# Optimization experiments

Hardware: AMD Instinct MI355X
Metric: run time of the kernel (lower is better)

The kernel has to match this reference:

```python
import math
import jax
import jax.numpy as jnp
from jax import lax
import numpy as np

D_MODEL = 1024
BATCH = 8
SEQ = 8192
DEPTH = 2

HEAD_DIM = 64
MIX_HALF = D_MODEL // 2
GLA_HEADS = MIX_HALF // HEAD_DIM
FOX_HEADS = MIX_HALF // HEAD_DIM
GLA_RANK = 16
GLA_TAU = 16.0
GLA_CHUNK = 64
FOX_BLOCK = 128
S5_GROUP_WIDTH = 16
S5_GROUPS = MIX_HALF // S5_GROUP_WIDTH
S5_STATE = 64
S5_CHUNK = 128
SGU_GROUPS = 8
SGU_GROUP_WIDTH = MIX_HALF // SGU_GROUPS
SGU_CHUNK = 128
D_FF = 4 * D_MODEL
N_EVEN = (DEPTH + 1) // 2
N_ODD = DEPTH // 2
EPS = 1e-6
EVEN_SIZES = (MIX_HALF, MIX_HALF, MIX_HALF, MIX_HALF, GLA_RANK, MIX_HALF, MIX_HALF, MIX_HALF, FOX_HEADS)
EVEN_SPLITS = tuple(int(v) for v in np.cumsum(EVEN_SIZES)[:-1])
EVEN_WIDTH = int(sum(EVEN_SIZES))
ODD_WIDTH = 3 * MIX_HALF


def _rms(x):
    x = x.astype(jnp.float32)
    return x * lax.rsqrt(jnp.mean(x * x, axis=-1, keepdims=True) + EPS)


def _gla(q, k, v, log_a):
    B, S, H, Dh = q.shape
    n = S // GLA_CHUNK

    def chunks(t):
        return t.astype(jnp.float32).reshape(B, n, GLA_CHUNK, H, Dh).transpose(1, 0, 3, 2, 4)

    q = q.astype(jnp.float32) * (Dh ** -0.5)
    mask = jnp.tril(jnp.ones((GLA_CHUNK, GLA_CHUNK), dtype=bool))

    def step(state, inp):
        qc, kc, vc, lc = inp
        bc = jnp.cumsum(lc, axis=2)
        o_inter = jnp.einsum('bhtk,bhkv->bhtv', qc * jnp.exp(bc), state)
        diff = bc[:, :, :, None, :] - bc[:, :, None, :, :]
        decay = jnp.exp(jnp.where(mask[:, :, None], diff, -jnp.inf))
        scores = jnp.einsum('bhtk,bhtsk,bhsk->bhts', qc, decay, kc)
        o = o_inter + jnp.einsum('bhts,bhsv->bhtv', scores, vc)
        b_last = bc[:, :, -1:, :]
        state = (jnp.exp(b_last[:, :, 0, :])[..., None] * state
                 + jnp.einsum('bhsk,bhsv->bhkv', kc * jnp.exp(b_last - bc), vc))
        return state, o

    state0 = jnp.zeros((B, H, Dh, Dh), jnp.float32)
    _, o = lax.scan(step, state0, (chunks(q), chunks(k), chunks(v), chunks(log_a)))
    return o.transpose(1, 0, 3, 2, 4).reshape(B, S, H, Dh)


def _fox(q, k, v, f_logit, q_gain, k_gain):
    B, S, H, Dh = q.shape
    q = (_rms(q) * q_gain).transpose(0, 2, 1, 3)
    k = (_rms(k) * k_gain).transpose(0, 2, 1, 3)
    v = v.astype(jnp.float32).transpose(0, 2, 1, 3)
    cum = jnp.cumsum(jax.nn.log_sigmoid(f_logit.astype(jnp.float32)), axis=1).transpose(0, 2, 1)
    nb = S // FOX_BLOCK
    qb = q.reshape(B, H, nb, FOX_BLOCK, Dh).transpose(2, 0, 1, 3, 4)
    cb = cum.reshape(B, H, nb, FOX_BLOCK).transpose(2, 0, 1, 3)
    pos = jnp.arange(S, dtype=jnp.int32)
    pb = pos.reshape(nb, FOX_BLOCK)
    scale = Dh ** -0.5

    def block(args):
        qi, ci, pi = args
        logits = (jnp.einsum('bhqd,bhkd->bhqk', qi, k) * scale
                  + ci[..., None] - cum[:, :, None, :])
        logits = jnp.where(pi[:, None] >= pos[None, :], logits, -jnp.inf)
        return jnp.einsum('bhqk,bhkd->bhqd', jax.nn.softmax(logits, axis=-1), v)

    out = lax.map(block, (qb, cb, pb))
    return out.transpose(1, 0, 3, 2, 4).reshape(B, S, H, Dh)


def _ssm_combine(e1, e2):
    a1r, a1i, b1r, b1i = e1
    a2r, a2i, b2r, b2i = e2
    return (a2r * a1r - a2i * a1i,
            a2r * a1i + a2i * a1r,
            a2r * b1r - a2i * b1i + b2r,
            a2r * b1i + a2i * b1r + b2i)


def _s5(u, lam_re, lam_im, log_dt, b_re, b_im, c_re, c_im, d_skip):
    B, S, _ = u.shape
    f32 = jnp.float32
    lam_re, lam_im, b_re, b_im, c_re, c_im, d_skip = (
        t.astype(f32) for t in (lam_re, lam_im, b_re, b_im, c_re, c_im, d_skip))
    dt = jnp.exp(log_dt.astype(f32))[:, None]
    mag = jnp.exp(lam_re * dt)
    ang = lam_im * dt
    abar_re = mag * jnp.cos(ang)
    abar_im = mag * jnp.sin(ang)
    den = lam_re * lam_re + lam_im * lam_im
    coef_re = ((abar_re - 1.0) * lam_re + abar_im * lam_im) / den
    coef_im = (abar_im * lam_re - (abar_re - 1.0) * lam_im) / den
    bbar_re = coef_re[..., None] * b_re - coef_im[..., None] * b_im
    bbar_im = coef_re[..., None] * b_im + coef_im[..., None] * b_re
    n = S // S5_CHUNK
    uc = u.astype(f32).reshape(B, n, S5_CHUNK, S5_GROUPS, S5_GROUP_WIDTH).transpose(1, 0, 2, 3, 4)

    def step(carry, u_chunk):
        x_re0, x_im0 = carry
        bu_re = jnp.einsum('bcgi,gpi->bcgp', u_chunk, bbar_re)
        bu_im = jnp.einsum('bcgi,gpi->bcgp', u_chunk, bbar_im)
        a_re = jnp.broadcast_to(abar_re, bu_re.shape)
        a_im = jnp.broadcast_to(abar_im, bu_re.shape)
        acc_re, acc_im, x_re, x_im = lax.associative_scan(
            _ssm_combine, (a_re, a_im, bu_re, bu_im), axis=1)
        x_re = x_re + acc_re * x_re0[:, None] - acc_im * x_im0[:, None]
        x_im = x_im + acc_re * x_im0[:, None] + acc_im * x_re0[:, None]
        y = (jnp.einsum('bcgp,gip->bcgi', x_re, c_re)
             - jnp.einsum('bcgp,gip->bcgi', x_im, c_im)
             + d_skip * u_chunk)
        return (x_re[:, -1], x_im[:, -1]), y

    zeros = jnp.zeros((B, S5_GROUPS, S5_STATE), f32)
    _, y = lax.scan(step, (zeros, zeros), uc)
    return y.transpose(1, 0, 2, 3, 4).reshape(B, S, MIX_HALF)


def _sgu(z, ln_gain, ln_bias, w_s, b_s):
    B, S, _ = z.shape
    z = jax.nn.gelu(z.astype(jnp.float32))
    u, v = z[..., :MIX_HALF], z[..., MIX_HALF:]
    mu = jnp.mean(v, axis=-1, keepdims=True)
    var = jnp.mean(jnp.square(v - mu), axis=-1, keepdims=True)
    v = (v - mu) * lax.rsqrt(var + EPS) * ln_gain + ln_bias
    n = S // SGU_CHUNK
    v = v.reshape(B, n, SGU_CHUNK, SGU_GROUPS, SGU_GROUP_WIDTH)
    mask = jnp.tril(jnp.ones((SGU_CHUNK, SGU_CHUNK), dtype=bool))
    w = jnp.where(mask[None], w_s.astype(jnp.float32), 0.0)
    mixed = jnp.einsum('gts,bnsgc->bntgc', w, v) + b_s.astype(jnp.float32).T[None, None, :, :, None]
    return u * mixed.reshape(B, S, MIX_HALF)


def _even_mixer(h, w_in, w_out, w_lr, b_lr, gla_gain, b_f, q_gain, k_gain):
    B, S, _ = h.shape
    proj = jnp.einsum('bsd,de->bse', h, w_in)
    gq, gk, gv, gg, glr, fq, fk, fv, ff = jnp.split(proj, EVEN_SPLITS, axis=-1)

    def heads(t):
        return t.reshape(B, S, -1, HEAD_DIM)

    log_a = jax.nn.log_sigmoid((jnp.einsum('bsr,re->bse', glr, w_lr) + b_lr).astype(jnp.float32)) / GLA_TAU
    o_gla = _gla(heads(gq), heads(gk), heads(gv), heads(log_a))
    o_gla = _rms(o_gla) * gla_gain * jax.nn.silu(heads(gg).astype(jnp.float32))
    o_fox = _fox(heads(fq), heads(fk), heads(fv), ff + b_f, q_gain, k_gain)
    mixed = jnp.concatenate([o_gla.reshape(B, S, -1), o_fox.reshape(B, S, -1)], axis=-1)
    return jnp.einsum('bse,ed->bsd', mixed.astype(h.dtype), w_out)


def _odd_mixer(h, w_in, w_out, lam_re, lam_im, log_dt, b_re, b_im, c_re, c_im, d_skip,
               w_glu, b_glu, ln_gain, ln_bias, w_s, b_s):
    proj = jnp.einsum('bsd,de->bse', h, w_in)
    s5_in, sgu_z = proj[..., :MIX_HALF], proj[..., MIX_HALF:]
    y = jax.nn.gelu(_s5(s5_in, lam_re, lam_im, log_dt, b_re, b_im, c_re, c_im, d_skip))
    y = y * jax.nn.sigmoid(jnp.einsum('bse,ef->bsf', y, w_glu.astype(jnp.float32)) + b_glu)
    y_sgu = _sgu(sgu_z, ln_gain, ln_bias, w_s, b_s)
    mixed = jnp.concatenate([y, y_sgu], axis=-1)
    return jnp.einsum('bse,ed->bsd', mixed.astype(h.dtype), w_out)


def setup_inputs(seed: int = 0) -> dict:
    key = jax.random.key(seed)
    ks = jax.random.split(key, 30)
    f32 = jnp.float32

    def nrm(k, shape, scale):
        return jax.random.normal(k, shape, f32) * scale

    n_idx = jnp.arange(S5_STATE, dtype=f32)
    return {
        "x": nrm(ks[0], (BATCH, SEQ, D_MODEL), 1.0),
        "c": nrm(ks[1], (BATCH, D_MODEL), 1.0),
        "ada_w": nrm(ks[2], (DEPTH, D_MODEL, 6 * D_MODEL), D_MODEL ** -0.5),
        "ada_b": nrm(ks[3], (DEPTH, 6 * D_MODEL), 0.01),
        "even_w_in": nrm(ks[4], (N_EVEN, D_MODEL, EVEN_WIDTH), D_MODEL ** -0.5),
        "even_w_out": nrm(ks[5], (N_EVEN, D_MODEL, D_MODEL), D_MODEL ** -0.5),
        "gla_w_lr": nrm(ks[6], (N_EVEN, GLA_RANK, MIX_HALF), GLA_RANK ** -0.5),
        "gla_b_lr": nrm(ks[7], (N_EVEN, MIX_HALF), 0.01),
        "gla_gain": 1.0 + nrm(ks[8], (N_EVEN, GLA_HEADS, HEAD_DIM), 0.01),
        "fox_b_f": nrm(ks[9], (N_EVEN, FOX_HEADS), 0.01),
        "fox_q_gain": 1.0 + nrm(ks[10], (N_EVEN, FOX_HEADS, HEAD_DIM), 0.01),
        "fox_k_gain": 1.0 + nrm(ks[11], (N_EVEN, FOX_HEADS, HEAD_DIM), 0.01),
        "odd_w_in": nrm(ks[12], (N_ODD, D_MODEL, ODD_WIDTH), D_MODEL ** -0.5),
        "odd_w_out": nrm(ks[13], (N_ODD, D_MODEL, D_MODEL), D_MODEL ** -0.5),
        "s5_lam_re": -0.5 + nrm(ks[14], (N_ODD, S5_GROUPS, S5_STATE), 0.01),
        "s5_lam_im": jnp.pi * n_idx + nrm(ks[15], (N_ODD, S5_GROUPS, S5_STATE), 0.01),
        "s5_log_dt": jax.random.uniform(ks[16], (N_ODD, S5_GROUPS), f32,
                                        minval=math.log(1e-3), maxval=math.log(1e-1)),
        "s5_b_re": nrm(ks[17], (N_ODD, S5_GROUPS, S5_STATE, S5_GROUP_WIDTH), (2 * S5_GROUP_WIDTH) ** -0.5),
        "s5_b_im": nrm(ks[18], (N_ODD, S5_GROUPS, S5_STATE, S5_GROUP_WIDTH), (2 * S5_GROUP_WIDTH) ** -0.5),
        "s5_c_re": nrm(ks[19], (N_ODD, S5_GROUPS, S5_GROUP_WIDTH, S5_STATE), (2 * S5_STATE) ** -0.5),
        "s5_c_im": nrm(ks[20], (N_ODD, S5_GROUPS, S5_GROUP_WIDTH, S5_STATE), (2 * S5_STATE) ** -0.5),
        "s5_d": nrm(ks[21], (N_ODD, S5_GROUPS, S5_GROUP_WIDTH), 1.0),
        "s5_w_glu": nrm(ks[22], (N_ODD, MIX_HALF, MIX_HALF), MIX_HALF ** -0.5),
        "s5_b_glu": nrm(ks[23], (N_ODD, MIX_HALF), 0.01),
        "sgu_ln_gain": 1.0 + nrm(ks[24], (N_ODD, MIX_HALF), 0.01),
        "sgu_ln_bias": nrm(ks[25], (N_ODD, MIX_HALF), 0.01),
        "sgu_w_s": nrm(ks[26], (N_ODD, SGU_GROUPS, SGU_CHUNK, SGU_CHUNK), SGU_CHUNK ** -0.5),
        "sgu_b_s": 1.0 + nrm(ks[27], (N_ODD, SGU_GROUPS, SGU_CHUNK), 0.01),
        "mlp_w1": nrm(ks[28], (DEPTH, D_MODEL, D_FF), D_MODEL ** -0.5),
        "mlp_w2": nrm(ks[29], (DEPTH, D_FF, D_MODEL), D_FF ** -0.5),
    }


def reference(x, c, ada_w, ada_b, even_w_in, even_w_out, gla_w_lr, gla_b_lr, gla_gain,
              fox_b_f, fox_q_gain, fox_k_gain, odd_w_in, odd_w_out, s5_lam_re, s5_lam_im,
# ... rest of the reference not shown
```

## Files before the change

### kernel.hip

```cpp
#include <hip/hip_runtime.h>
#include <hip/hip_cooperative_groups.h>
#include <cstdio>
namespace cg = cooperative_groups;

#define LAS __attribute__((address_space(3)))
#define GAS __attribute__((address_space(1)))
typedef unsigned short bf16_t;
typedef short bf16x8 __attribute__((ext_vector_type(8)));
typedef short bf16x4 __attribute__((ext_vector_type(4)));
typedef float f32x4 __attribute__((ext_vector_type(4)));
typedef float f32x2 __attribute__((ext_vector_type(2)));
typedef unsigned u32x4 __attribute__((ext_vector_type(4)));
typedef unsigned u32x2 __attribute__((ext_vector_type(2)));

constexpr int T = 65536, SEQ = 8192, D = 1024, FFD = 4096;
constexpr int LD0 = 3840, LD1 = 1536;
constexpr int C_GQ = 0, C_GK = 512, C_GV = 1024, C_GG = 1536, C_FQ = 2048, C_FK = 2560, C_FV = 3072, C_LR = 3584, C_FF = 3600;
constexpr float EPS = 1e-6f;
constexpr size_t MiB = 1u << 20;
constexpr size_t WS_CTL = 0, WS_WIN0 = 2 * MiB, WS_WOUT0 = 10 * MiB, WS_W1_0 = 12 * MiB, WS_W2_0 = 20 * MiB, WS_WIN1 = 28 * MiB, WS_WOUT1 = 31 * MiB,
                 WS_WGLU = 33 * MiB, WS_W1_1 = 34 * MiB, WS_W2_1 = 42 * MiB, WS_WSB = 50 * MiB, WS_MOD = 51 * MiB, WS_S5P = 52 * MiB, WS_CUM = 53 * MiB,
                 WS_H = 64 * MiB, WS_MIX = 192 * MiB, WS_BIG = 320 * MiB, WS_WB0 = 832 * MiB, WS_WB1 = 896 * MiB, WS_WB2 = 920 * MiB, WS_END = 984 * MiB;
constexpr size_t WS_PRM = 56 * MiB, WS_ROWSS = 57 * MiB  , WS_SHW = 61 * MiB  , WS_YS5 = WS_BIG + 256 * MiB;
constexpr int PR_WLR = 0, PR_BLR = 8192, PR_GGAIN = 8704, PR_BF = 9216, PR_QG = 9280, PR_KG = 9792, PR_S5D = 10304, PR_BGLU = 10816, PR_LNG = 11328, PR_LNB = 11840, PR_BS = 12352;
constexpr size_t S5_ABAR = 0, S5_BB = 16384, S5_CM = 16384 + 131072;
constexpr int LDS_BYTES = 147456;
constexpr int NT = 512;

struct Args { const float* in[30]; float* out; unsigned char* ws; };

typedef __bf16 bf16x2_t __attribute__((ext_vector_type(2)));
__device__ __forceinline__ unsigned pkbf(float lo, float hi) { f32x2 v = {lo, hi}; bf16x2_t b = __builtin_convertvector(v, bf16x2_t); return __builtin_bit_cast(unsigned, b); }
__device__ __forceinline__ float bflo(unsigned w) { return __uint_as_float(w << 16); }
__device__ __forceinline__ float bfhi(unsigned w) { return __uint_as_float(w & 0xffff0000u); }
__device__ __forceinline__ void unpack8(u32x4 w, float* f) { f[0] = bflo(w.x); f[1] = bfhi(w.x); f[2] = bflo(w.y); f[3] = bfhi(w.y); f[4] = bflo(w.z); f[5] = bfhi(w.z); f[6] = bflo(w.w); f[7] = bfhi(w.w); }
__device__ __forceinline__ float sigmoidf_(float x) { return 1.0f / (1.0f + __expf(-x)); }
__device__ __forceinline__ float siluf_(float x) { return x * sigmoidf_(x); }
__device__ __forceinline__ float gelu_tanh(float x) { const float u = 1.5957691216057308f * (x + 0.044715f * x * x * x); return x * sigmoidf_(u); }
__device__ __forceinline__ float logsig(float x) { return fminf(x, 0.f) - __logf(1.0f + __expf(-fabsf(x))); }
__device__ __forceinline__ int otid() { int t = threadIdx.x; asm volatile("" : "+v"(t)); return t; }
#define LDS_WAIT() asm volatile("s_waitcnt lgkmcnt(0)" ::: "memory")
#define BAR_LDS() do { asm volatile("s_waitcnt lgkmcnt(0)" ::: "memory"); __builtin_amdgcn_s_barrier(); asm volatile("" ::: "memory"); } while (0)
#define MFMA16(a, b, c) __builtin_amdgcn_mfma_f32_16x16x32_bf16((a), (b), (c), 0, 0, 0)
__device__ __forceinline__ bf16x8 as_bf16x8(u32x4 v) { return __builtin_bit_cast(bf16x8, v); }

// ... 285 lines not shown
    }
    {
        if (blockIdx.x == 0 && tid == 0) { unsigned* ctl = (unsigned*)(ws + WS_CTL); __hip_atomic_store(ctl, 0u, __ATOMIC_RELAXED, __HIP_MEMORY_SCOPE_AGENT); __hip_atomic_store(ctl + 64, 0u, __ATOMIC_RELAXED, __HIP_MEMORY_SCOPE_AGENT); }
        const int gt = blockIdx.x * NT + tid, NGT = gridDim.x * NT;
        bf16_t* win0 = (bf16_t*)(ws + WS_WIN0);
        for (int i = gt; i < 256 * 1024; i += NGT) { const int n = i >> 10, k = i & 1023; float v = 0.f;
            if (n < 16) v = a.in[4][(size_t)k * 3608 + 2048 + n]; else if (n < 24) v = a.in[4][(size_t)k * 3608 + 3600 + (n - 16)];
            win0[(size_t)(3584 + n) * 1024 + k] = (bf16_t)(pkbf(v, 0.f) & 0xffffu); }
        bf16_t* wsb = (bf16_t*)(ws + WS_WSB);
        for (int i = gt; i < 8 * 128 * 128; i += NGT) { const int t = (i >> 7) & 127, s = i & 127; const float v = (s <= t) ? a.in[26][i] : 0.f; wsb[i] = (bf16_t)(pkbf(v, 0.f) & 0xffffu); }
        { float* prm = (float*)(ws + WS_PRM);
          for (int i = gt; i < 8192; i += NGT) prm[PR_WLR + i] = a.in[6][i];
          for (int i = gt; i < 1024; i += NGT) prm[PR_BS + i] = a.in[27][i];
          for (int i = gt; i < 512; i += NGT) { prm[PR_BLR + i] = a.in[7][i]; prm[PR_GGAIN + i] = a.in[8][i]; prm[PR_QG + i] = a.in[10][i]; prm[PR_KG + i] = a.in[11][i]; prm[PR_S5D + i] = a.in[21][i];
              prm[PR_BGLU + i] = a.in[23][i]; prm[PR_LNG + i] = a.in[24][i]; prm[PR_LNB + i] = a.in[25][i]; }
          for (int i = gt; i < 8; i += NGT) prm[PR_BF + i] = a.in[9][i]; }
        float* abar = (float*)(ws + WS_S5P + S5_ABAR); bf16_t* Bb = (bf16_t*)(ws + WS_S5P + S5_BB); bf16_t* Cm = (bf16_t*)(ws + WS_S5P + S5_CM);
        for (int i = gt; i < 32 * 64; i += NGT) { const int g = i >> 6, p = i & 63;
            const float lr = a.in[14][i], li = a.in[15][i], dt = expf(a.in[16][g]);
            const float mag = expf(lr * dt), ang = li * dt, ar = mag * cosf(ang), ai = mag * sinf(ang), den = lr * lr + li * li;
            const float cr = ((ar - 1.0f) * lr + ai * li) / den, ci = (ai * lr - (ar - 1.0f) * li) / den;
            abar[2 * i] = ar; abar[2 * i + 1] = ai;
            for (int k = 0; k < 16; ++k) { const float br = a.in[17][(size_t)i * 16 + k], bi = a.in[18][(size_t)i * 16 + k];
                Bb[((size_t)g * 128 + p) * 16 + k] = (bf16_t)(pkbf(cr * br - ci * bi, 0.f) & 0xffffu);
                Bb[((size_t)g * 128 + 64 + p) * 16 + k] = (bf16_t)(pkbf(cr * bi + ci * br, 0.f) & 0xffffu); } }
        for (int i = gt; i < 32 * 16 * 64; i += NGT) { const int gi = i >> 6, p = i & 63;
            Cm[(size_t)gi * 128 + p] = (bf16_t)(pkbf(a.in[19][i], 0.f) & 0xffffu); Cm[(size_t)gi * 128 + 64 + p] = (bf16_t)(pkbf(-a.in[20][i], 0.f) & 0xffffu); }
    }
}

__device__ __forceinline__ void norm_phase(const float* x, const float* mod, int off_sh, int off_sc, bf16_t* H) {
    const int tid_ = otid(); const int lane = tid_ & 63, gw = blockIdx.x * 8 + (tid_ >> 6), NGW = gridDim.x * 8;
    for (int m = gw; m < T; m += NGW) {
        const GAS f32x4* xr = (const GAS f32x4*)(x + (size_t)m * D) + lane;
        const GAS float* mp = (const GAS float*)mod + (size_t)(m >> 13) * 6144;
        f32x4 v[4]; float s = 0.f;
#pragma unroll
        for (int j = 0; j < 4; ++j) { v[j] = xr[64 * j]; s += (v[j].x * v[j].x + v[j].y * v[j].y) + (v[j].z * v[j].z + v[j].w * v[j].w); }
#pragma unroll
        for (int o = 1; o < 64; o <<= 1) s += __shfl_xor(s, o);
        const float r = rsqrtf(s * (1.0f / D) + EPS);
        GAS u32x2* o8 = (GAS u32x2*)(H + (size_t)m * D) + lane;
#pragma unroll
        for (int j = 0; j < 4; ++j) { const f32x4 sc = *((const GAS f32x4*)(mp + off_sc) + lane + 64 * j), sh = *((const GAS f32x4*)(mp + off_sh) + lane + 64 * j);
            const f32x4 y = v[j] * r * (sc + 1.0f) + sh; u32x2 w; w.x = pkbf(y.x, y.y); w.y = pkbf(y.z, y.w); o8[64 * j] = w; }
    }
}

__device__ __forceinline__ void prep_item(unsigned char* ws, LAS unsigned char* lds, int item) {
    const int tid = otid(), lane = tid & 63, wave = tid >> 6;
// ... 71 lines not shown
    for (int h = 0; h < 8; ++h) { float v = run[h];
#pragma unroll
        for (int d = 1; d < 64; d <<= 1) { const float o = __shfl_up(v, d); if (lane >= d) v += o; }
        incl[h] = v; }
    if (lane == 63) {
#pragma unroll
        for (int h = 0; h < 8; ++h) wt[wave * 8 + h] = incl[h]; }
    __syncthreads();
    float off[8];
#pragma unroll
    for (int h = 0; h < 8; ++h) { float o = incl[h] - run[h]; for (int w = 0; w < wave; ++w) o += wt[w * 8 + h]; off[h] = o; }
    for (int i = 0; i < 16; ++i) { const u32x4 w = *(const u32x4*)(P0 + (m0 + i) * LD0 + C_FF); float f[8]; unpack8(w, f);
#pragma unroll
        for (int h = 0; h < 8; ++h) { off[h] += logsig(f[h] + bf[h]); cum[(size_t)(b * 8 + h) * SEQ + 16 * tid + i] = off[h]; } }
}

__device__ __forceinline__ int q_next(unsigned* ctr, LAS int* slot) {
    __syncthreads();
    if (threadIdx.x == 0) *slot = (int)atomicAdd(ctr, 1u);
    __syncthreads();
    return *slot;
}

__device__ __forceinline__ void gla_item(unsigned char* ws, LAS unsigned char* lds, int b, int h) {
    const int tid = otid(), lane = tid & 63, w = __builtin_amdgcn_readfirstlane(tid >> 6), c = lane & 15, q = lane >> 4;
    const GAS bf16_t* P0 = (const GAS bf16_t*)(ws + WS_BIG); GAS bf16_t* MIX = (GAS bf16_t*)(ws + WS_MIX); const GAS float* BC = (const GAS float*)(ws + WS_H); const GAS float* prm = (const GAS float*)(ws + WS_PRM);
    LAS bf16_t* Qp = (LAS bf16_t*)(lds); LAS bf16_t* Kp = (LAS bf16_t*)(lds + 9216); LAS bf16_t* Kt = (LAS bf16_t*)(lds + 18432); LAS bf16_t* Vt = (LAS bf16_t*)(lds + 27648);
    LAS bf16_t* Pm = (LAS bf16_t*)(lds + 36864); LAS bf16_t* St = (LAS bf16_t*)(lds + 46080); LAS float* dec = (LAS float*)(lds + 55296);
    LAS float* wl = (LAS float*)(lds + 55552); LAS float* blr = (LAS float*)(lds + 59648);
    for (int i = tid; i < 2304; i += NT) ((LAS unsigned*)St)[i] = 0u;
    float gain[16];
#pragma unroll
    for (int vi = 0; vi < 4; ++vi)
#pragma unroll
        for (int j = 0; j < 4; ++j) gain[vi * 4 + j] = prm[PR_GGAIN + h * 64 + 16 * vi + 4 * q + j];
    f32x4 sacc[4];
#pragma unroll
    for (int vi = 0; vi < 4; ++vi) sacc[vi] = (f32x4){0.f, 0.f, 0.f, 0.f};
    const size_t rowbase = (size_t)b * SEQ;
    u32x4 rq, rk, rv; f32x4 rb0, rb1, re0, re1; u32x2 rg[4];
#define GLA_LOAD(ch_) do { const size_t m_ = rowbase + 64 * (ch_) + lane; const GAS bf16_t* p = P0 + m_ * LD0; \
        rq = *(const GAS u32x4*)(p + C_GQ + 64 * h + 8 * w); rk = *(const GAS u32x4*)(p + C_GK + 64 * h + 8 * w); rv = *(const GAS u32x4*)(p + C_GV + 64 * h + 8 * w); \
        const GAS float* pb = BC + m_ * 512 + 64 * h + 8 * w; rb0 = *(const GAS f32x4*)pb; rb1 = *(const GAS f32x4*)(pb + 4); \
        const GAS float* pe = BC + (rowbase + 64 * (ch_) + 63) * 512 + 64 * h + 8 * w; re0 = *(const GAS f32x4*)pe; re1 = *(const GAS f32x4*)(pe + 4); \
        if (w < 4) { const GAS bf16_t* pg = P0 + (rowbase + 64 * (ch_) + 16 * w + c) * LD0 + C_GG + 64 * h + 4 * q; _Pragma("unroll") for (int vi_ = 0; vi_ < 4; ++vi_) rg[vi_] = *(const GAS u32x2*)(pg + 16 * vi_); } } while (0)
    GLA_LOAD(0);
    __syncthreads();
    for (int ch = 0; ch < 128; ++ch) {
        u32x2 gcur[4];
#pragma unroll
        for (int vi = 0; vi < 4; ++vi) gcur[vi] = rg[vi];
        {
            const float bc[8] = {rb0[0], rb0[1], rb0[2], rb0[3], rb1[0], rb1[1], rb1[2], rb1[3]};
            const float ble[8] = {re0[0], re0[1], re0[2], re0[3], re1[0], re1[1], re1[2], re1[3]};
            float qf[8], kf[8]; unpack8(rq, qf); unpack8(rk, kf);
            float qp[8], kp[8], kpp[8], bl[8];
#pragma unroll
            for (int j = 0; j < 8; ++j) { bl[j] = ble[j]; qp[j] = qf[j] * 0.125f * __expf(bc[j]); kp[j] = kf[j] * __expf(-bc[j]); kpp[j] = kf[j] * __expf(bl[j] - bc[j]); }
            u32x4 wq, wk; wq.x = pkbf(qp[0], qp[1]); wq.y = pkbf(qp[2], qp[3]); wq.z = pkbf(qp[4], qp[5]); wq.w = pkbf(qp[6], qp[7]);
            wk.x = pkbf(kp[0], kp[1]); wk.y = pkbf(kp[2], kp[3]); wk.z = pkbf(kp[4], kp[5]); wk.w = pkbf(kp[6], kp[7]);
            *(LAS u32x4*)(Qp + lane * 72 + 8 * w) = wq; *(LAS u32x4*)(Kp + lane * 72 + 8 * w) = wk;
            const unsigned vv[4] = {rv.x, rv.y, rv.z, rv.w};
#pragma unroll
            for (int j = 0; j < 8; ++j) { Kt[(8 * w + j) * 72 + lane] = (bf16_t)(pkbf(kpp[j], 0.f) & 0xffffu); Vt[(8 * w + j) * 72 + lane] = (bf16_t)((j & 1) ? (vv[j >> 1] >> 16) : (vv[j >> 1] & 0xffffu)); }
            if (lane == 63) {
#pragma unroll
                for (int j = 0; j < 8; ++j) dec[8 * w + j] = __expf(bl[j]); }
        }
        if (ch + 1 < 128) GLA_LOAD(ch + 1);
        BAR_LDS();
        f32x4 oacc[4];
        {
            const int ti = w & 3;
            const bf16x8 qf0 = *(const LAS bf16x8*)(Qp + (16 * ti + c) * 72 + 8 * q), qf1 = *(const LAS bf16x8*)(Qp + (16 * ti + c) * 72 + 8 * q + 32);
#pragma unroll
            for (int u = 0; u < 2; ++u) { const int si = 2 * (w >> 2) + u; f32x4 acc = (f32x4){0.f, 0.f, 0.f, 0.f};
                if (si <= ti) { const bf16x8 k0 = *(const LAS bf16x8*)(Kp + (16 * si + c) * 72 + 8 * q), k1 = *(const LAS bf16x8*)(Kp + (16 * si + c) * 72 + 8 * q + 32);
                    acc = MFMA16(k0, qf0, acc); acc = MFMA16(k1, qf1, acc);
#pragma unroll
                    for (int j = 0; j < 4; ++j) if (16 * si + 4 * q + j > 16 * ti + c) acc[j] = 0.f; }
                u32x2 pw; pw.x = pkbf(acc[0], acc[1]); pw.y = pkbf(acc[2], acc[3]);
                *(LAS u32x2*)(Pm + (16 * ti + c) * 72 + 16 * si + 4 * q) = pw; }
            if (w < 4) {
#pragma unroll
                for (int vi = 0; vi < 4; ++vi) { const bf16x8 s0 = *(const LAS bf16x8*)(St + (16 * vi + c) * 72 + 8 * q), s1 = *(const LAS bf16x8*)(St + (16 * vi + c) * 72 + 8 * q + 32);
                    f32x4 acc = (f32x4){0.f, 0.f, 0.f, 0.f}; acc = MFMA16(s0, qf0, acc); acc = MFMA16(s1, qf1, acc); oacc[vi] = acc; } }
        }
        BAR_LDS();
        if (w < 4) {
            const bf16x8 p0 = *(const LAS bf16x8*)(Pm + (16 * w + c) * 72 + 8 * q), p1 = *(const LAS bf16x8*)(Pm + (16 * w + c) * 72 + 8 * q + 32);
            float ssq = 0.f;
#pragma unroll
// ... 125 lines not shown
        for (int di = 0; di < 4; ++di) { u32x2 ow; ow.x = pkbf(oacc[di][0] * inv, oacc[di][1] * inv); ow.y = pkbf(oacc[di][2] * inv, oacc[di][3] * inv);
            *(GAS u32x2*)(MIX + m * D + 512 + 64 * h + 16 * di + 4 * q) = ow; }
    }
}

__device__ __forceinline__ void s5_item(unsigned char* ws, LAS unsigned char* lds, int b, int g) {
    const int tid = otid(), lane = tid & 63, w = __builtin_amdgcn_readfirstlane(tid >> 6), c = lane & 15, q = lane >> 4;
    const GAS bf16_t* P1 = (const GAS bf16_t*)(ws + WS_BIG); GAS bf16_t* YS = (GAS bf16_t*)(ws + WS_YS5);
    const GAS float* abar = (const GAS float*)(ws + WS_S5P + S5_ABAR); const GAS bf16_t* Bb = (const GAS bf16_t*)(ws + WS_S5P + S5_BB); const GAS bf16_t* Cm = (const GAS bf16_t*)(ws + WS_S5P + S5_CM);
    LAS float* bu = (LAS float*)(lds + w * 12800); LAS bf16_t* xs = (LAS bf16_t*)(lds + w * 12800 + 8448); LAS float* E = (LAS float*)(lds + 102400);
    const float ar = abar[(g * 64 + lane) * 2], ai = abar[(g * 64 + lane) * 2 + 1];
    float pr = ar, pi = ai;
#pragma unroll
    for (int i = 0; i < 10; ++i) { const float nr = pr * pr - pi * pi, ni = 2.0f * pr * pi; pr = nr; pi = ni; }
    bf16x8 bfr[8], cfr[4];
    const bf16x8 zero8 = (bf16x8){0, 0, 0, 0, 0, 0, 0, 0};
#pragma unroll
    for (int pt = 0; pt < 8; ++pt) bfr[pt] = (q < 2) ? *(const GAS bf16x8*)(Bb + ((size_t)(g * 128 + 16 * pt + c)) * 16 + 8 * q) : zero8;
#pragma unroll
    for (int kk = 0; kk < 4; ++kk) cfr[kk] = *(const GAS bf16x8*)(Cm + (size_t)(g * 16 + c) * 128 + 32 * kk + 8 * q);
    float dsk[4];
#pragma unroll
    for (int j = 0; j < 4; ++j) dsk[j] = ((const GAS float*)(ws + WS_PRM))[PR_S5D + g * 16 + 4 * q + j];
    float xr = 0.f, xi = 0.f;
    for (int pass = 0; pass < 2; ++pass) {
        const size_t mbase = (size_t)b * SEQ + 1024 * w + c;
        bf16x8 uf_n = (q < 2) ? *(const GAS bf16x8*)(P1 + mbase * LD1 + 16 * g + 8 * q) : zero8;
        u32x2 uw_n = *(const GAS u32x2*)(P1 + mbase * LD1 + 16 * g + 4 * q);
        for (int sc = 0; sc < 64; ++sc) {
            const size_t m = mbase + 16 * sc;
            const bf16x8 uf = uf_n; const u32x2 uw = uw_n;
            if (sc + 1 < 64) { const size_t mn = m + 16;
                uf_n = (q < 2) ? *(const GAS bf16x8*)(P1 + mn * LD1 + 16 * g + 8 * q) : zero8; uw_n = *(const GAS u32x2*)(P1 + mn * LD1 + 16 * g + 4 * q); }
#pragma unroll
            for (int pt = 0; pt < 8; ++pt) { f32x4 acc = (f32x4){0.f, 0.f, 0.f, 0.f}; acc = MFMA16(bfr[pt], uf, acc); *(LAS f32x4*)(bu + c * 132 + 16 * pt + 4 * q) = acc; }
            LDS_WAIT();
#pragma unroll
            for (int tt = 0; tt < 16; ++tt) { const float br = bu[tt * 132 + lane], bi = bu[tt * 132 + 64 + lane];
                const float nr = ar * xr - ai * xi + br, ni = ar * xi + ai * xr + bi; xr = nr; xi = ni;
                if (pass) { xs[tt * 136 + lane] = (bf16_t)(pkbf(xr, 0.f) & 0xffffu); xs[tt * 136 + 64 + lane] = (bf16_t)(pkbf(xi, 0.f) & 0xffffu); } }
            if (pass) {
                LDS_WAIT();
                f32x4 acc = (f32x4){0.f, 0.f, 0.f, 0.f};
#pragma unroll
                for (int kk = 0; kk < 4; ++kk) { const bf16x8 xf = *(const LAS bf16x8*)(xs + c * 136 + 32 * kk + 8 * q); acc = MFMA16(cfr[kk], xf, acc); }
                const float y0 = gelu_tanh(acc[0] + dsk[0] * bflo(uw.x)), y1 = gelu_tanh(acc[1] + dsk[1] * bfhi(uw.x)), y2 = gelu_tanh(acc[2] + dsk[2] * bflo(uw.y)), y3 = gelu_tanh(acc[3] + dsk[3] * bfhi(uw.y));
                u32x2 ow; ow.x = pkbf(y0, y1); ow.y = pkbf(y2, y3);
                *(GAS u32x2*)(YS + m * 512 + 16 * g + 4 * q) = ow;
            }
            LDS_WAIT();
        }
        if (pass == 0) {
            E[w * 128 + lane] = xr; E[w * 128 + 64 + lane] = xi;
            __syncthreads();
            float cr = 0.f, ci = 0.f;
            for (int w2 = 0; w2 < w; ++w2) { const float er = E[w2 * 128 + lane], ei = E[w2 * 128 + 64 + lane]; const float nr = pr * cr - pi * ci + er, ni = pr * ci + pi * cr + ei; cr = nr; ci = ni; }
            xr = cr; xi = ci;
        }
    }
}

__device__ __forceinline__ void sgu_item(unsigned char* ws, LAS unsigned char* lds, int b, int n) {
    const int tid = otid(), lane = tid & 63, w = __builtin_amdgcn_readfirstlane(tid >> 6), c = lane & 15, q = lane >> 4;
    const GAS bf16_t* P1 = (const GAS bf16_t*)(ws + WS_BIG); GAS bf16_t* MIX = (GAS bf16_t*)(ws + WS_MIX); const GAS bf16_t* wsb = (const GAS bf16_t*)(ws + WS_WSB);
    LAS bf16_t* Vt = (LAS bf16_t*)lds;
    const size_t m0 = (size_t)b * SEQ + 128 * n;
    {
        const int s = tid >> 2, qq = tid & 3; const GAS bf16_t* vp = P1 + (m0 + s) * LD1 + 1024 + 128 * qq;
        u32x4 rv[16]; float sum = 0.f, ssq = 0.f;
#pragma unroll
        for (int i = 0; i < 16; ++i) { rv[i] = *(const GAS u32x4*)(vp + 8 * i); float f[8]; unpack8(rv[i], f);
#pragma unroll
            for (int e = 0; e < 8; ++e) { sum += f[e]; ssq += f[e] * f[e]; } }
        sum += __shfl_xor(sum, 1); sum += __shfl_xor(sum, 2); ssq += __shfl_xor(ssq, 1); ssq += __shfl_xor(ssq, 2);
        const float mu = sum * (1.0f / 512.0f), var = fmaxf(ssq * (1.0f / 512.0f) - mu * mu, 0.f), rstd = rsqrtf(var + EPS);
        const GAS float* lg = (const GAS float*)(ws + WS_PRM) + PR_LNG + 128 * qq; const GAS float* lb = (const GAS float*)(ws + WS_PRM) + PR_LNB + 128 * qq;
#pragma unroll
        for (int i = 0; i < 16; ++i) { float f[8]; unpack8(rv[i], f);
            const f32x4 g0 = *(const GAS f32x4*)(lg + 8 * i), g1 = *(const GAS f32x4*)(lg + 8 * i + 4), b0 = *(const GAS f32x4*)(lb + 8 * i), b1 = *(const GAS f32x4*)(lb + 8 * i + 4);
#pragma unroll
// ... 94 lines not shown
    GSYNC(0);
    unsigned char* const ws0 = a.ws; const float* const x00 = a.in[0]; float* const xout0 = a.out;
    unsigned kb = 1;
    for (int ph = 1; ph <= 16; ++ph) {
        if (ph == 6 || ph == 9 || ph == 14) continue;
        unsigned char* ws = ws0; const float* x0 = x00; float* xout = xout0;
        asm volatile("" : "+s"(ws), "+s"(x0), "+s"(xout));

        const float* mod = (const float*)(ws + WS_MOD);
        bf16_t* H = (bf16_t*)(ws + WS_H); bf16_t* MIX = (bf16_t*)(ws + WS_MIX); bf16_t* BIG = (bf16_t*)(ws + WS_BIG);
        unsigned* ctl = (unsigned*)(ws + WS_CTL);
        const int layer = ph >= 9;
        const GAS float* modl = (const GAS float*)mod + (size_t)layer * 8 * 6144;
        GAS float* rowss = (GAS float*)(ws + WS_ROWSS); const GAS float* shw = (const GAS float*)(ws + WS_SHW);
#ifndef REPEAT_PH
#define REPEAT_PH -1
#endif
        for (int rep = 0; rep < ((ph == REPEAT_PH) ? 2 : 1); ++rep) {
        pg8::Gemm g{nullptr, nullptr, T, 0, 0, 0}; pg8::Epi E{0, 0, nullptr, 0, nullptr, nullptr, nullptr, nullptr, nullptr, nullptr, nullptr, 0};
        switch (ph) {
        case 1: norm_phase(x0, mod, 0, 1024, H); break;
        case 3: cum_phase(ws, lds); break;
        case 4:
            for (;;) { const int it = q_next(ctl + 256 * rep, slot); if (it >= 64 + 1024 + 152) break;
                if (it < 64) gla_item(ws, lds, it >> 3, it & 7); else if (it < 64 + 1024) { const int f = it - 64; fox_item(ws, lds, f >> 7, (f >> 4) & 7, f & 15); }
                else prep_item(ws, lds, it - 64 - 1024); }
            break;
        case 11:
            for (;;) { const int it = q_next(ctl + 64 + 256 * rep, slot); if (it >= 256 + 512) break;
                if (it < 256) s5_item(ws, lds, it >> 5, it & 31); else { const int f = it - 256; sgu_item(ws, lds, f >> 6, f & 63); } }
            break;
        case 2: g.A = H; g.Bt = (const bf16_t*)(ws + WS_WIN0); g.N = LD0; g.K = D; E.mode = 0; E.O = (GAS bf16_t*)BIG; E.ldc = LD0; break;
        case 5: g.A = MIX; g.Bt = (const bf16_t*)(ws + WS_WOUT0); g.N = D; g.K = D; E.mode = 6; E.O = (GAS bf16_t*)H; E.base32 = (const GAS float*)x0; E.gate = modl + 2048; E.rowss = rowss; break;
        case 7: g.A = H; g.Bt = (const bf16_t*)(ws + WS_WB0); g.bbatch = (size_t)FFD * D * 2; g.N = FFD; g.K = D; E.mode = 5; E.sub = 1; E.O = (GAS bf16_t*)BIG; E.ldc = FFD; E.rowss = rowss; E.shw = shw; E.ldsh = FFD; break;
        case 8: g.A = BIG; g.Bt = (const bf16_t*)(ws + WS_W2_0); g.N = D; g.K = FFD; E.mode = 7; E.O = (GAS bf16_t*)H; E.gate = modl + 5120; E.rowss = rowss; break;
        case 10: g.A = H; g.Bt = (const bf16_t*)(ws + WS_WB1); g.bbatch = (size_t)LD1 * D * 2; g.N = LD1; g.K = D; E.mode = 5; E.sub = 2; E.O = (GAS bf16_t*)BIG; E.ldc = LD1; E.rowss = rowss; E.shw = shw + 8 * 4096; E.ldsh = LD1; break;
        case 12: g.A = (const bf16_t*)(ws + WS_YS5); g.Bt = (const bf16_t*)(ws + WS_WGLU); g.N = 512; g.K = 512; E.mode = 3; E.O = (GAS bf16_t*)MIX; E.Y = (const GAS bf16_t*)(ws + WS_YS5); E.bias = (const GAS float*)(ws + WS_PRM) + PR_BGLU; break;
        case 13: g.A = MIX; g.Bt = (const bf16_t*)(ws + WS_WOUT1); g.N = D; g.K = D; E.mode = 7; E.O = (GAS bf16_t*)H; E.gate = modl + 2048; E.rowss = rowss; break;
        case 15: g.A = H; g.Bt = (const bf16_t*)(ws + WS_WB2); g.bbatch = (size_t)FFD * D * 2; g.N = FFD; g.K = D; E.mode = 5; E.sub = 1; E.O = (GAS bf16_t*)BIG; E.ldc = FFD; E.rowss = rowss; E.shw = shw + 16 * 4096; E.ldsh = FFD; break;
        case 16: g.A = BIG; g.Bt = (const bf16_t*)(ws + WS_W2_1); g.N = D; g.K = FFD; E.mode = 8; E.O = (GAS bf16_t*)H; E.out32 = (GAS float*)xout; E.gate = modl + 5120; break;
        default: break;
        }
        if (g.K != 0) { pg8::StaticOrder S; S.init(T, g.N, gridDim.x, blockIdx.x); pg8::gemm_phase(lds, g, S, E); }
        }
        if (ph != 16) { GSYNC(kb); ++kb; }
    }
}

extern "C" void kernel_launch(void* const* d_in, const int* in_sizes, int n_in, void* d_out, int out_size, void* d_ws, size_t ws_size, hipStream_t stream) {
    static int grid = 0;
    if (grid == 0) {
        if (n_in != 30 || out_size != T * D || ws_size < WS_END) { fprintf(stderr, "kernel_launch: unexpected shapes (n_in %d out %d ws %zu)\n", n_in, out_size, ws_size); grid = -1; return; }
        int dev = 0, cus = 0, per_cu = 0;
        hipGetDevice(&dev); hipDeviceGetAttribute(&cus, hipDeviceAttributeMultiprocessorCount, dev);
        hipFuncSetAttribute((const void*)mega_fwd, hipFuncAttributeMaxDynamicSharedMemorySize, LDS_BYTES);
        hipOccupancyMaxActiveBlocksPerMultiprocessor(&per_cu, (const void*)mega_fwd, NT, LDS_BYTES);
        if (per_cu < 1) { fprintf(stderr, "kernel_launch: occupancy query says %d blocks/CU\n", per_cu); per_cu = 1; }
        grid = cus * 1;
        (void)hipGetLastError();
    }
    if (grid < 0) return;
    (void)hipMemsetAsync((char*)d_ws + WS_CTL, 0, 32768, stream);
    Args a{};
    for (int i = 0; i < 30; ++i) a.in[i] = (const float*)d_in[i];
    a.out = (float*)d_out; a.ws = (unsigned char*)d_ws;
    void* args[] = {&a};
    hipError_t e = hipLaunchCooperativeKernel((const void*)mega_fwd, dim3(grid), dim3(NT), args, LDS_BYTES, stream);
    if (e != hipSuccess) fprintf(stderr, "cooperative launch failed: %s (grid %d)\n", hipGetErrorString(e), grid);
}
```

Measured before the change: 4.484 ms.

## Split GLA sequence into four segments with cross-block state handoff; pipeline S5 scan

Each GLA (batch, head) item is split into four 32-chunk segments. Earlier segments first compute a local end state and decay sum, publish them to workspace, and set a flag. Later segments spin-wait on those flags and combine the states before running their own output pass. This gives the GLA phase four times as many work items, so the critical path is shorter and load balance with FoX is better, at the cost of redundant state computation and cross-block spin synchronisation. Separately, the S5 scan interleaves the real and imaginary parts to use packed f32x2 math, double-buffers the state tile, and software-pipelines the B·u MFMA and C·x output one step ahead.

```diff
diff --git a/kernel.hip b/kernel.hip
--- a/kernel.hip
+++ b/kernel.hip
@@ -20,7 +20,7 @@
 constexpr size_t MiB = 1u << 20;
 constexpr size_t WS_CTL = 0, WS_WIN0 = 2 * MiB, WS_WOUT0 = 10 * MiB, WS_W1_0 = 12 * MiB, WS_W2_0 = 20 * MiB, WS_WIN1 = 28 * MiB, WS_WOUT1 = 31 * MiB,
                  WS_WGLU = 33 * MiB, WS_W1_1 = 34 * MiB, WS_W2_1 = 42 * MiB, WS_WSB = 50 * MiB, WS_MOD = 51 * MiB, WS_S5P = 52 * MiB, WS_CUM = 53 * MiB,
-                 WS_H = 64 * MiB, WS_MIX = 192 * MiB, WS_BIG = 320 * MiB, WS_WB0 = 832 * MiB, WS_WB1 = 896 * MiB, WS_WB2 = 920 * MiB, WS_END = 984 * MiB;
+                 WS_H = 64 * MiB, WS_MIX = 192 * MiB, WS_BIG = 320 * MiB, WS_WB0 = 832 * MiB, WS_WB1 = 896 * MiB, WS_WB2 = 920 * MiB, WS_GLAE = 984 * MiB  , WS_GLAD = 990 * MiB  , WS_END = 992 * MiB;
 constexpr size_t WS_PRM = 56 * MiB, WS_ROWSS = 57 * MiB  , WS_SHW = 61 * MiB  , WS_YS5 = WS_BIG + 256 * MiB;
 constexpr int PR_WLR = 0, PR_BLR = 8192, PR_GGAIN = 8704, PR_BF = 9216, PR_QG = 9280, PR_KG = 9792, PR_S5D = 10304, PR_BGLU = 10816, PR_LNG = 11328, PR_LNB = 11840, PR_BS = 12352;
 constexpr size_t S5_ABAR = 0, S5_BB = 16384, S5_CM = 16384 + 131072;
@@ -352,10 +352,10 @@
             const float cr = ((ar - 1.0f) * lr + ai * li) / den, ci = (ai * lr - (ar - 1.0f) * li) / den;
             abar[2 * i] = ar; abar[2 * i + 1] = ai;
             for (int k = 0; k < 16; ++k) { const float br = a.in[17][(size_t)i * 16 + k], bi = a.in[18][(size_t)i * 16 + k];
-                Bb[((size_t)g * 128 + p) * 16 + k] = (bf16_t)(pkbf(cr * br - ci * bi, 0.f) & 0xffffu);
-                Bb[((size_t)g * 128 + 64 + p) * 16 + k] = (bf16_t)(pkbf(cr * bi + ci * br, 0.f) & 0xffffu); } }
+                Bb[((size_t)g * 128 + 2 * p) * 16 + k] = (bf16_t)(pkbf(cr * br - ci * bi, 0.f) & 0xffffu);
+                Bb[((size_t)g * 128 + 2 * p + 1) * 16 + k] = (bf16_t)(pkbf(cr * bi + ci * br, 0.f) & 0xffffu); } }
         for (int i = gt; i < 32 * 16 * 64; i += NGT) { const int gi = i >> 6, p = i & 63;
-            Cm[(size_t)gi * 128 + p] = (bf16_t)(pkbf(a.in[19][i], 0.f) & 0xffffu); Cm[(size_t)gi * 128 + 64 + p] = (bf16_t)(pkbf(-a.in[20][i], 0.f) & 0xffffu); }
+            Cm[(size_t)gi * 128 + 2 * p] = (bf16_t)(pkbf(a.in[19][i], 0.f) & 0xffffu); Cm[(size_t)gi * 128 + 2 * p + 1] = (bf16_t)(pkbf(-a.in[20][i], 0.f) & 0xffffu); }
     }
 }
 
@@ -473,7 +473,7 @@
     return *slot;
 }
 
-__device__ __forceinline__ void gla_item(unsigned char* ws, LAS unsigned char* lds, int b, int h) {
+__device__ __forceinline__ void gla_item(unsigned char* ws, LAS unsigned char* lds, int b, int h, int seg) {
     const int tid = otid(), lane = tid & 63, w = __builtin_amdgcn_readfirstlane(tid >> 6), c = lane & 15, q = lane >> 4;
     const GAS bf16_t* P0 = (const GAS bf16_t*)(ws + WS_BIG); GAS bf16_t* MIX = (GAS bf16_t*)(ws + WS_MIX); const GAS float* BC = (const GAS float*)(ws + WS_H); const GAS float* prm = (const GAS float*)(ws + WS_PRM);
     LAS bf16_t* Qp = (LAS bf16_t*)(lds); LAS bf16_t* Kp = (LAS bf16_t*)(lds + 9216); LAS bf16_t* Kt = (LAS bf16_t*)(lds + 18432); LAS bf16_t* Vt = (LAS bf16_t*)(lds + 27648);
@@ -495,9 +495,74 @@
         const GAS float* pb = BC + m_ * 512 + 64 * h + 8 * w; rb0 = *(const GAS f32x4*)pb; rb1 = *(const GAS f32x4*)(pb + 4); \
         const GAS float* pe = BC + (rowbase + 64 * (ch_) + 63) * 512 + 64 * h + 8 * w; re0 = *(const GAS f32x4*)pe; re1 = *(const GAS f32x4*)(pe + 4); \
         if (w < 4) { const GAS bf16_t* pg = P0 + (rowbase + 64 * (ch_) + 16 * w + c) * LD0 + C_GG + 64 * h + 4 * q; _Pragma("unroll") for (int vi_ = 0; vi_ < 4; ++vi_) rg[vi_] = *(const GAS u32x2*)(pg + 16 * vi_); } } while (0)
-    GLA_LOAD(0);
+    const int c0 = 32 * seg, item = (b * 8 + h) * 4 + seg;
+    GAS float* EG = (GAS float*)(ws + WS_GLAE); GAS float* DG = (GAS float*)(ws + WS_GLAD); unsigned* flags = (unsigned*)(ws + WS_CTL) + 8192;
     __syncthreads();
-    for (int ch = 0; ch < 128; ++ch) {
+    if (seg < 3) {
+        float sumbl[8];
+#pragma unroll
+        for (int j = 0; j < 8; ++j) sumbl[j] = 0.f;
+        GLA_LOAD(c0);
+        for (int ch = c0; ch < c0 + 32; ++ch) {
+            {
+                const float bc[8] = {rb0[0], rb0[1], rb0[2], rb0[3], rb1[0], rb1[1], rb1[2], rb1[3]};
+                const float bl[8] = {re0[0], re0[1], re0[2], re0[3], re1[0], re1[1], re1[2], re1[3]};
+                float kf[8]; unpack8(rk, kf);
+                const unsigned vv[4] = {rv.x, rv.y, rv.z, rv.w};
+#pragma unroll
+                for (int j = 0; j < 8; ++j) { sumbl[j] += bl[j]; Kt[(8 * w + j) * 72 + lane] = (bf16_t)(pkbf(kf[j] * __expf(bl[j] - bc[j]), 0.f) & 0xffffu); Vt[(8 * w + j) * 72 + lane] = (bf16_t)((j & 1) ? (vv[j >> 1] >> 16) : (vv[j >> 1] & 0xffffu)); }
+                if (lane == 63) {
+#pragma unroll
+                    for (int j = 0; j < 8; ++j) dec[8 * w + j] = __expf(bl[j]); }
+            }
+            if (ch + 1 < c0 + 32) GLA_LOAD(ch + 1);
+            BAR_LDS();
+            if (w >= 4) {
+                const int ki = w - 4;
+                const f32x4 d4 = *(const LAS f32x4*)(dec + 16 * ki + 4 * q);
+                const bf16x8 k0 = *(const LAS bf16x8*)(Kt + (16 * ki + c) * 72 + 8 * q), k1 = *(const LAS bf16x8*)(Kt + (16 * ki + c) * 72 + 8 * q + 32);
+#pragma unroll
+                for (int vi = 0; vi < 4; ++vi) { const bf16x8 v0 = *(const LAS bf16x8*)(Vt + (16 * vi + c) * 72 + 8 * q), v1 = *(const LAS bf16x8*)(Vt + (16 * vi + c) * 72 + 8 * q + 32);
+                    f32x4 s2 = sacc[vi] * d4; s2 = MFMA16(k0, v0, s2); s2 = MFMA16(k1, v1, s2); sacc[vi] = s2; }
+            }
+            BAR_LDS();
+        }
+        if (w >= 4) { const int ki = w - 4; GAS float* ep = EG + (size_t)item * 4096;
+#pragma unroll
+            for (int vi = 0; vi < 4; ++vi)
+#pragma unroll
+                for (int j = 0; j < 4; ++j) ep[(16 * ki + 4 * q + j) * 64 + 16 * vi + c] = sacc[vi][j]; }
+        if (lane == 0) {
+#pragma unroll
+            for (int j = 0; j < 8; ++j) DG[(size_t)item * 64 + 8 * w + j] = sumbl[j]; }
+        asm volatile("s_waitcnt vmcnt(0)" ::: "memory");
+        __syncthreads();
+        if (tid == 0) { __builtin_amdgcn_fence(__ATOMIC_RELEASE, "agent"); asm volatile("s_waitcnt vmcnt(0)" ::: "memory"); __hip_atomic_store(flags + item, 1u, __ATOMIC_RELAXED, __HIP_MEMORY_SCOPE_AGENT); }
+    }
+    GLA_LOAD(c0);
+#pragma unroll
+    for (int vi = 0; vi < 4; ++vi) sacc[vi] = (f32x4){0.f, 0.f, 0.f, 0.f};
+    if (seg > 0) {
+        if (tid == 0) {
+            for (int s2 = 0; s2 < seg; ++s2) { unsigned sp = 0; while (__hip_atomic_load(flags + item - seg + s2, __ATOMIC_RELAXED, __HIP_MEMORY_SCOPE_AGENT) == 0u) { __builtin_amdgcn_s_sleep(2); if (++sp > (1u << 22)) break; } }
+            __builtin_amdgcn_fence(__ATOMIC_ACQUIRE, "agent"); asm volatile("s_waitcnt vmcnt(0)" ::: "memory");
+        }
+        __syncthreads();
+        if (w >= 4) { const int ki = w - 4;
+            for (int s2 = 0; s2 < seg; ++s2) { const GAS float* ep = EG + (size_t)(item - seg + s2) * 4096; const GAS float* dp = DG + (size_t)(item - seg + s2) * 64 + 16 * ki + 4 * q;
+                float dv[4];
+#pragma unroll
+                for (int j = 0; j < 4; ++j) dv[j] = __expf(__hip_atomic_load(dp + j, __ATOMIC_RELAXED, __HIP_MEMORY_SCOPE_AGENT));
+#pragma unroll
+                for (int vi = 0; vi < 4; ++vi)
+#pragma unroll
+                    for (int j = 0; j < 4; ++j) sacc[vi][j] = dv[j] * sacc[vi][j] + __hip_atomic_load(ep + (16 * ki + 4 * q + j) * 64 + 16 * vi + c, __ATOMIC_RELAXED, __HIP_MEMORY_SCOPE_AGENT); }
+#pragma unroll
+            for (int vi = 0; vi < 4; ++vi) { u32x2 sw; sw.x = pkbf(sacc[vi][0], sacc[vi][1]); sw.y = pkbf(sacc[vi][2], sacc[vi][3]); *(LAS u32x2*)(St + (16 * vi + c) * 72 + 16 * ki + 4 * q) = sw; }
+        }
+    }
+    __syncthreads();
+    for (int ch = c0; ch < c0 + 32; ++ch) {
         u32x2 gcur[4];
 #pragma unroll
         for (int vi = 0; vi < 4; ++vi) gcur[vi] = rg[vi];
@@ -518,7 +583,7 @@
 #pragma unroll
                 for (int j = 0; j < 8; ++j) dec[8 * w + j] = __expf(bl[j]); }
         }
-        if (ch + 1 < 128) GLA_LOAD(ch + 1);
+        if (ch + 1 < c0 + 32) GLA_LOAD(ch + 1);
         BAR_LDS();
         f32x4 oacc[4];
         {
@@ -690,40 +755,61 @@
     float dsk[4];
 #pragma unroll
     for (int j = 0; j < 4; ++j) dsk[j] = ((const GAS float*)(ws + WS_PRM))[PR_S5D + g * 16 + 4 * q + j];
-    float xr = 0.f, xi = 0.f;
+    f32x2 x2 = {0.f, 0.f}; const f32x2 a1 = {ar, ar}, a2 = {-ai, ai};
+    LAS bf16_t* xs1 = (LAS bf16_t*)(lds + 106496 + w * 4352);
     for (int pass = 0; pass < 2; ++pass) {
         const size_t mbase = (size_t)b * SEQ + 1024 * w + c;
-        bf16x8 uf_n = (q < 2) ? *(const GAS bf16x8*)(P1 + mbase * LD1 + 16 * g + 8 * q) : zero8;
-        u32x2 uw_n = *(const GAS u32x2*)(P1 + mbase * LD1 + 16 * g + 4 * q);
+        bf16x8 uf_a = (q < 2) ? *(const GAS bf16x8*)(P1 + mbase * LD1 + 16 * g + 8 * q) : zero8;
+        bf16x8 uf_b = (q < 2) ? *(const GAS bf16x8*)(P1 + (mbase + 16) * LD1 + 16 * g + 8 * q) : zero8;
+        u32x2 uw_cur = *(const GAS u32x2*)(P1 + mbase * LD1 + 16 * g + 4 * q), uw_nxt = *(const GAS u32x2*)(P1 + (mbase + 16) * LD1 + 16 * g + 4 * q), uw_prev = uw_cur;
+        f32x4 abu[8];
+#pragma unroll
+        for (int pt = 0; pt < 8; ++pt) abu[pt] = MFMA16(bfr[pt], uf_a, ((f32x4){0.f, 0.f, 0.f, 0.f}));
         for (int sc = 0; sc < 64; ++sc) {
             const size_t m = mbase + 16 * sc;
-            const bf16x8 uf = uf_n; const u32x2 uw = uw_n;
-            if (sc + 1 < 64) { const size_t mn = m + 16;
-                uf_n = (q < 2) ? *(const GAS bf16x8*)(P1 + mn * LD1 + 16 * g + 8 * q) : zero8; uw_n = *(const GAS u32x2*)(P1 + mn * LD1 + 16 * g + 4 * q); }
-#pragma unroll
-            for (int pt = 0; pt < 8; ++pt) { f32x4 acc = (f32x4){0.f, 0.f, 0.f, 0.f}; acc = MFMA16(bfr[pt], uf, acc); *(LAS f32x4*)(bu + c * 132 + 16 * pt + 4 * q) = acc; }
+            LAS bf16_t* xw = (sc & 1) ? xs1 : xs; LAS bf16_t* xr = (sc & 1) ? xs : xs1;
+#pragma unroll
+            for (int pt = 0; pt < 8; ++pt) *(LAS f32x4*)(bu + c * 132 + 16 * pt + 4 * q) = abu[pt];
+            const bf16x8 uf_use = uf_b;
+            if (sc + 2 < 64) { uf_b = (q < 2) ? *(const GAS bf16x8*)(P1 + (m + 32) * LD1 + 16 * g + 8 * q) : zero8; }
+            u32x2 uw_n2 = uw_nxt; if (sc + 2 < 64) uw_n2 = *(const GAS u32x2*)(P1 + (m + 32) * LD1 + 16 * g + 4 * q);
+#pragma unroll
+            for (int pt = 0; pt < 8; ++pt) abu[pt] = MFMA16(bfr[pt], uf_use, ((f32x4){0.f, 0.f, 0.f, 0.f}));
+            bf16x8 xf[4];
+            if (pass && sc > 0) {
+#pragma unroll
+                for (int kk = 0; kk < 4; ++kk) xf[kk] = *(const LAS bf16x8*)(xr + c * 136 + 32 * kk + 8 * q); }
             LDS_WAIT();
 #pragma unroll
-            for (int tt = 0; tt < 16; ++tt) { const float br = bu[tt * 132 + lane], bi = bu[tt * 132 + 64 + lane];
-                const float nr = ar * xr - ai * xi + br, ni = ar * xi + ai * xr + bi; xr = nr; xi = ni;
-                if (pass) { xs[tt * 136 + lane] = (bf16_t)(pkbf(xr, 0.f) & 0xffffu); xs[tt * 136 + 64 + lane] = (bf16_t)(pkbf(xi, 0.f) & 0xffffu); } }
-            if (pass) {
-                LDS_WAIT();
+            for (int tt = 0; tt < 16; ++tt) { const f32x2 bb = *(const LAS f32x2*)(bu + tt * 132 + 2 * lane);
+                const f32x2 t2 = a1 * x2 + bb; const f32x2 xsw = {x2.y, x2.x}; x2 = a2 * xsw + t2;
+                if (pass) *(LAS unsigned*)(xw + tt * 136 + 2 * lane) = pkbf(x2.x, x2.y); }
+            if (pass && sc > 0) {
                 f32x4 acc = (f32x4){0.f, 0.f, 0.f, 0.f};
 #pragma unroll
-                for (int kk = 0; kk < 4; ++kk) { const bf16x8 xf = *(const LAS bf16x8*)(xs + c * 136 + 32 * kk + 8 * q); acc = MFMA16(cfr[kk], xf, acc); }
-                const float y0 = gelu_tanh(acc[0] + dsk[0] * bflo(uw.x)), y1 = gelu_tanh(acc[1] + dsk[1] * bfhi(uw.x)), y2 = gelu_tanh(acc[2] + dsk[2] * bflo(uw.y)), y3 = gelu_tanh(acc[3] + dsk[3] * bfhi(uw.y));
+                for (int kk = 0; kk < 4; ++kk) acc = MFMA16(cfr[kk], xf[kk], acc);
+                const float y0 = gelu_tanh(acc[0] + dsk[0] * bflo(uw_prev.x)), y1 = gelu_tanh(acc[1] + dsk[1] * bfhi(uw_prev.x)), y2 = gelu_tanh(acc[2] + dsk[2] * bflo(uw_prev.y)), y3 = gelu_tanh(acc[3] + dsk[3] * bfhi(uw_prev.y));
                 u32x2 ow; ow.x = pkbf(y0, y1); ow.y = pkbf(y2, y3);
-                *(GAS u32x2*)(YS + m * 512 + 16 * g + 4 * q) = ow;
+                *(GAS u32x2*)(YS + (m - 16) * 512 + 16 * g + 4 * q) = ow;
             }
+            uw_prev = uw_cur; uw_cur = uw_nxt; uw_nxt = uw_n2;
+        }
+        if (pass) {
             LDS_WAIT();
+            f32x4 acc = (f32x4){0.f, 0.f, 0.f, 0.f};
+#pragma unroll
+            for (int kk = 0; kk < 4; ++kk) { const bf16x8 xf = *(const LAS bf16x8*)(xs1 + c * 136 + 32 * kk + 8 * q); acc = MFMA16(cfr[kk], xf, acc); }
+            const float y0 = gelu_tanh(acc[0] + dsk[0] * bflo(uw_prev.x)), y1 = gelu_tanh(acc[1] + dsk[1] * bfhi(uw_prev.x)), y2 = gelu_tanh(acc[2] + dsk[2] * bflo(uw_prev.y)), y3 = gelu_tanh(acc[3] + dsk[3] * bfhi(uw_prev.y));
+            u32x2 ow; ow.x = pkbf(y0, y1); ow.y = pkbf(y2, y3);
+            *(GAS u32x2*)(YS + (mbase + 16 * 63) * 512 + 16 * g + 4 * q) = ow;
+            LDS_WAIT();
         }
         if (pass == 0) {
-            E[w * 128 + lane] = xr; E[w * 128 + 64 + lane] = xi;
+            E[w * 128 + lane] = x2.x; E[w * 128 + 64 + lane] = x2.y;
             __syncthreads();
             float cr = 0.f, ci = 0.f;
             for (int w2 = 0; w2 < w; ++w2) { const float er = E[w2 * 128 + lane], ei = E[w2 * 128 + 64 + lane]; const float nr = pr * cr - pi * ci + er, ni = pr * ci + pi * cr + ei; cr = nr; ci = ni; }
-            xr = cr; xi = ci;
+            x2.x = cr; x2.y = ci;
         }
     }
 }
@@ -864,9 +950,9 @@
         case 1: norm_phase(x0, mod, 0, 1024, H); break;
         case 3: cum_phase(ws, lds); break;
         case 4:
-            for (;;) { const int it = q_next(ctl + 256 * rep, slot); if (it >= 64 + 1024 + 152) break;
-                if (it < 64) gla_item(ws, lds, it >> 3, it & 7); else if (it < 64 + 1024) { const int f = it - 64; fox_item(ws, lds, f >> 7, (f >> 4) & 7, f & 15); }
-                else prep_item(ws, lds, it - 64 - 1024); }
+            for (;;) { const int it = q_next(ctl + 256 * rep, slot); if (it >= 256 + 1024 + 152) break;
+                if (it < 256) gla_item(ws, lds, (it & 63) >> 3, it & 7, it >> 6); else if (it < 256 + 1024) { const int f = it - 256; fox_item(ws, lds, f >> 7, (f >> 4) & 7, f & 15); }
+                else prep_item(ws, lds, it - 256 - 1024); }
             break;
         case 11:
             for (;;) { const int it = q_next(ctl + 64 + 256 * rep, slot); if (it >= 256 + 512) break;
@@ -902,7 +988,7 @@
         (void)hipGetLastError();
     }
     if (grid < 0) return;
-    (void)hipMemsetAsync((char*)d_ws + WS_CTL, 0, 32768, stream);
+    (void)hipMemsetAsync((char*)d_ws + WS_CTL, 0, 65536, stream);
     Args a{};
     for (int i = 0; i < 30; ++i) a.in[i] = (const float*)d_in[i];
     a.out = (float*)d_out; a.ws = (unsigned char*)d_ws;
```

Measured after the change: 4.370 ms. 2.5% less time.
